# Performance work log

Hardware: AMD Instinct MI355X
Metric: run time of the kernel (lower is better)

Reference implementation:

```python
import math
import jax, jax.numpy as jnp
from jax import lax

D_MODEL = 1024
BATCH = 8
SEQ = 2048
DEPTH = 1
DEC_BATCH = 128
DEC_SEQ = 8

D_MIX = D_MODEL
D_GLA = D_MIX // 2
GLA_HEADS = 4
GLA_DV = D_GLA // GLA_HEADS
GLA_DK = GLA_DV // 2
GLA_KDIM = GLA_HEADS * GLA_DK
GLA_GATE_RANK = 16
GLA_GATE_NORM = 16.0
GLA_CHUNK = 64
D_S5 = D_MIX - D_GLA
S5_GROUP = 16
S5_GROUPS = D_S5 // S5_GROUP
S5_STATE = 64
N_META = 16
D_FF = ((-(-(8 * D_MODEL) // 3) + 255) // 256) * 256
D_IN = 2 * GLA_KDIM + 2 * D_GLA + GLA_GATE_RANK + D_S5
EPS = 1e-6


def rms_norm(x, g):
    xf = x.astype(jnp.float32)
    y = xf * lax.rsqrt(jnp.mean(xf * xf, axis=-1, keepdims=True) + EPS)
    return (y * g.astype(jnp.float32)).astype(x.dtype)


def gla_chunked(q, k, v, lg, s0, chunk):
    bsz, length, nh, dk = q.shape
    dv = v.shape[-1]
    nc = length // chunk

    def to_chunks(t):
        return t.reshape(bsz, nc, chunk, nh, t.shape[-1]).transpose(1, 0, 3, 2, 4)

    qc, kc, vc, gc = to_chunks(q), to_chunks(k), to_chunks(v), to_chunks(lg)
    b = jnp.cumsum(gc, axis=3)
    b_last = b[:, :, :, -1:, :]
    q_dec = qc * jnp.exp(b)
    k_inv = kc * jnp.exp(-b)
    k_end = kc * jnp.exp(b_last - b)
    causal = jnp.tril(jnp.ones((chunk, chunk), dtype=bool))

    def step(S, xs):
        q_i, k_i, ke_i, v_i, bl_i = xs
        att = jnp.where(causal, jnp.einsum('bhtd,bhsd->bhts', q_i, k_i), 0.0)
        o = jnp.einsum('bhts,bhsv->bhtv', att, v_i) + jnp.einsum('bhtd,bhdv->bhtv', q_i, S)
        S = jnp.exp(bl_i[..., 0, :])[..., None] * S + jnp.einsum('bhsd,bhsv->bhdv', ke_i, v_i)
        return S, o

    S, o = lax.scan(step, s0, (q_dec, k_inv, k_end, vc, b_last))
    o = o.transpose(1, 0, 3, 2, 4).reshape(bsz, length, nh, dv)
    return o, S


def s5_scan(u, h0_re, h0_im, a_re, a_im, b_re, b_im, c_re, c_im, d_skip, log_dt):
    f32 = jnp.float32
    bsz, length, _ = u.shape
    uf = u.astype(f32)
    ug = uf.reshape(bsz, length, S5_GROUPS, S5_GROUP)
    lam_re = jnp.minimum(a_re.astype(f32), -1e-4)
    lam_im = a_im.astype(f32)
    dt = jnp.exp(log_dt.astype(f32))[:, None]
    mag = jnp.exp(lam_re * dt)
    abar_re = mag * jnp.cos(lam_im * dt)
    abar_im = mag * jnp.sin(lam_im * dt)
    den = lam_re * lam_re + lam_im * lam_im
    nr, ni = abar_re - 1.0, abar_im
    f_re = (nr * lam_re + ni * lam_im) / den
    f_im = (ni * lam_re - nr * lam_im) / den
    br, bi = b_re.astype(f32), b_im.astype(f32)
    bb_re = f_re[..., None] * br - f_im[..., None] * bi
    bb_im = f_re[..., None] * bi + f_im[..., None] * br
    bu_re = jnp.einsum('blgj,gnj->blgn', ug, bb_re)
    bu_im = jnp.einsum('blgj,gnj->blgn', ug, bb_im)
    a_r = jnp.broadcast_to(abar_re, bu_re.shape)
    a_i = jnp.broadcast_to(abar_im, bu_re.shape)

    def combine(e1, e2):
        a1r, a1i, b1r, b1i = e1
        a2r, a2i, b2r, b2i = e2
        return (a2r * a1r - a2i * a1i,
                a2r * a1i + a2i * a1r,
                a2r * b1r - a2i * b1i + b2r,
                a2r * b1i + a2i * b1r + b2i)

    pr, pi, hr, hi = lax.associative_scan(combine, (a_r, a_i, bu_re, bu_im), axis=1)
    h0r = h0_re.astype(f32)[:, None]
    h0i = h0_im.astype(f32)[:, None]
    h_re = pr * h0r - pi * h0i + hr
    h_im = pr * h0i + pi * h0r + hi
    y = (jnp.einsum('gjn,blgn->blgj', c_re.astype(f32), h_re)
         - jnp.einsum('gjn,blgn->blgj', c_im.astype(f32), h_im))
    y = y.reshape(bsz, length, D_S5) + d_skip.astype(f32) * uf
    return y, h_re[:, -1], h_im[:, -1]


def hybrid_layer(x, s_gla0, s5r0, s5i0, segments,
                 g_pre_mix, w_in, w_gk2, b_gk, gla_norm,
                 s5_a_re, s5_a_im, s5_b_re, s5_b_im, s5_c_re, s5_c_im, s5_d, s5_log_dt,
                 w_s5_glu, s5_norm, w_o, g_post_mix, g_pre_ffn, w_gate, w_up, w_down, g_post_ffn):
    f32 = jnp.float32
    bsz, length, _ = x.shape
    h = rms_norm(x, g_pre_mix)
    proj = h @ w_in
    cuts = [GLA_KDIM, 2 * GLA_KDIM, 2 * GLA_KDIM + D_GLA, 2 * GLA_KDIM + 2 * D_GLA,
            2 * GLA_KDIM + 2 * D_GLA + GLA_GATE_RANK]
    q, k, v, g, gk_lr, u = jnp.split(proj, cuts, axis=-1)

    lg = jax.nn.log_sigmoid((gk_lr @ w_gk2 + b_gk).astype(f32)) / GLA_GATE_NORM
    qh = q.astype(f32).reshape(bsz, length, GLA_HEADS, GLA_DK) * (GLA_DK ** -0.5)
    kh = k.astype(f32).reshape(bsz, length, GLA_HEADS, GLA_DK)
    vh = v.astype(f32).reshape(bsz, length, GLA_HEADS, GLA_DV)
    lgh = lg.reshape(bsz, length, GLA_HEADS, GLA_DK)
    S = s_gla0.astype(f32)
    outs = []
    start = 0
    for seg_len, chunk in segments:
        o, S = gla_chunked(qh[:, start:start + seg_len], kh[:, start:start + seg_len],
                           vh[:, start:start + seg_len], lgh[:, start:start + seg_len], S, chunk)
        outs.append(o)
        start += seg_len
    o_gla = jnp.concatenate(outs, axis=1)
    o_gla = rms_norm(o_gla, gla_norm).reshape(bsz, length, D_GLA)
    o_gla = (o_gla * jax.nn.silu(g.astype(f32))).astype(x.dtype)

    y5, h_re, h_im = s5_scan(u, s5r0, s5i0, s5_a_re, s5_a_im, s5_b_re, s5_b_im,
                             s5_c_re, s5_c_im, s5_d, s5_log_dt)
    y5 = jax.nn.gelu(y5)
    y5 = y5 * jax.nn.sigmoid(y5 @ w_s5_glu.astype(f32))
    y5 = rms_norm(y5, s5_norm).astype(x.dtype)

    mix = jnp.concatenate([o_gla, y5], axis=-1) @ w_o
    x = x + rms_norm(mix, g_post_mix)

    h = rms_norm(x, g_pre_ffn)
    f = (jax.nn.silu(h @ w_gate) * (h @ w_up)) @ w_down
    x = x + rms_norm(f, g_post_ffn)
    return x, S, h_re, h_im


def setup_inputs(seed: int = 0) -> dict:
    key = jax.random.key(seed)
    ks = iter(jax.random.split(key, 40))
    nrm = lambda shape, scale: jax.random.normal(next(ks), shape, jnp.float32) * scale
    gain = lambda shape: 1.0 + nrm(shape, 0.01)
    L = DEPTH
    n_idx = jnp.arange(S5_STATE, dtype=jnp.float32)
    return {
        "x_prompt": nrm((BATCH, SEQ, D_MODEL), 1.0),
        "x_sample": nrm((DEC_BATCH, DEC_SEQ, D_MODEL), 1.0),
        "state_gla": nrm((L, DEC_BATCH, GLA_HEADS, GLA_DK, GLA_DV), 0.3),
        "state_s5_re": nrm((L, DEC_BATCH, S5_GROUPS, S5_STATE), 0.1),
        "state_s5_im": nrm((L, DEC_BATCH, S5_GROUPS, S5_STATE), 0.1),
        "meta_tokens": nrm((N_META, D_MODEL), 1.0),
        "g_pre_mix": gain((L, D_MODEL)),
        "w_in": nrm((L, D_MODEL, D_IN), D_MODEL ** -0.5),
        "w_gk2": nrm((L, GLA_GATE_RANK, GLA_KDIM), GLA_GATE_RANK ** -0.5),
        "b_gk": nrm((L, GLA_KDIM), 0.01),
        "gla_norm": gain((L, GLA_DV)),
        "s5_a_re": -0.5 + nrm((L, S5_GROUPS, S5_STATE), 0.01),
        "s5_a_im": math.pi * n_idx + nrm((L, S5_GROUPS, S5_STATE), 0.01),
        "s5_b_re": nrm((L, S5_GROUPS, S5_STATE, S5_GROUP), (2.0 * S5_GROUP) ** -0.5),
        "s5_b_im": nrm((L, S5_GROUPS, S5_STATE, S5_GROUP), (2.0 * S5_GROUP) ** -0.5),
        "s5_c_re": nrm((L, S5_GROUPS, S5_GROUP, S5_STATE), (2.0 * S5_STATE) ** -0.5),
        "s5_c_im": nrm((L, S5_GROUPS, S5_GROUP, S5_STATE), (2.0 * S5_STATE) ** -0.5),
        "s5_d": nrm((L, D_S5), 0.5),
        "s5_log_dt": jax.random.uniform(next(ks), (L, S5_GROUPS), jnp.float32,
                                         math.log(1e-3), math.log(1e-1)),
        "w_s5_glu": nrm((L, D_S5, D_S5), D_S5 ** -0.5),
        "s5_norm": gain((L, D_S5)),
        "w_o": nrm((L, D_MIX, D_MODEL), D_MIX ** -0.5),
        "g_post_mix": gain((L, D_MODEL)),
        "g_pre_ffn": gain((L, D_MODEL)),
        "w_gate": nrm((L, D_MODEL, D_FF), D_MODEL ** -0.5),
        "w_up": nrm((L, D_MODEL, D_FF), D_MODEL ** -0.5),
        "w_down": nrm((L, D_FF, D_MODEL), D_FF ** -0.5),
        "g_post_ffn": gain((L, D_MODEL)),
    }


def reference(x_prompt, x_sample, state_gla, state_s5_re, state_s5_im, meta_tokens,
              g_pre_mix, w_in, w_gk2, b_gk, gla_norm,
              s5_a_re, s5_a_im, s5_b_re, s5_b_im, s5_c_re, s5_c_im, s5_d, s5_log_dt,
              w_s5_glu, s5_norm, w_o, g_post_mix, g_pre_ffn, w_gate, w_up, w_down, g_post_ffn):
    bp, seq_p, _ = x_prompt.shape
    bs, seq_s, _ = x_sample.shape
    meta = jnp.broadcast_to(meta_tokens.astype(x_prompt.dtype)[None], (bp, N_META, D_MODEL))
    xp = jnp.concatenate([meta, x_prompt], axis=1)
    xs = x_sample
    seg_prompt = ((N_META, N_META), (seq_p, GLA_CHUNK))
    seg_sample = ((seq_s, seq_s),)
    zeros_gla = jnp.zeros((bp, GLA_HEADS, GLA_DK, GLA_DV), jnp.float32)
    zeros_s5 = jnp.zeros((bp, S5_GROUPS, S5_STATE), jnp.float32)
    gp_l, rp_l, ip_l, gs_l, rs_l, is_l = [], [], [], [], [], []
    for l in range(DEPTH):
        w = (g_pre_mix[l], w_in[l], w_gk2[l], b_gk[l], gla_norm[l],
             s5_a_re[l], s5_a_im[l], s5_b_re[l], s5_b_im[l], s5_c_re[l], s5_c_im[l],
             s5_d[l], s5_log_dt[l], w_s5_glu[l], s5_norm[l], w_o[l], g_post_mix[l],
             g_pre_ffn[l], w_gate[l], w_up[l], w_down[l], g_post_ffn[l])
        xp, sg, sr, si = hybrid_layer(xp, zeros_gla, zeros_s5, zeros_s5, seg_prompt, *w)
        gp_l.append(sg); rp_l.append(sr); ip_l.append(si)
        xs, sg, sr, si = hybrid_layer(xs, state_gla[l], state_s5_re[l], state_s5_im[l],
                                      seg_sample, *w)
        gs_l.append(sg); rs_l.append(sr); is_l.append(si)
    y_prompt = xp[:, N_META:]
    y_sample = xs
    new_gla_prompt = jnp.stack(gp_l)
    new_s5_re_prompt = jnp.stack(rp_l)
    new_s5_im_prompt = jnp.stack(ip_l)
    new_gla_sample = jnp.stack(gs_l)
    new_s5_re_sample = jnp.stack(rs_l)
    new_s5_im_sample = jnp.stack(is_l)
    return (y_prompt, y_sample, new_gla_prompt, new_s5_re_prompt, new_s5_im_prompt,
            new_gla_sample, new_s5_re_sample, new_s5_im_sample)
```

## Files before the change

### kernel.hip

```cpp
#include <hip/hip_runtime.h>
#include <hip/hip_bf16.h>
#include <hip/hip_cooperative_groups.h>
#include <cstdio>
namespace cg = cooperative_groups;

#ifndef SINGLE_LAUNCH
#define SINGLE_LAUNCH 1
#endif

#define DEVINL __device__ __forceinline__
typedef unsigned short u16;
using bf16x8 = __attribute__((ext_vector_type(8))) short;
using f32x4 = __attribute__((ext_vector_type(4))) float;

constexpr int DM = 1024;
constexpr int NB = 8, SEQ = 2048, NMETA = 16, LP = SEQ + NMETA;
constexpr int MPROMPT = NB * LP;
constexpr int SB = 128, SS = 8, MSAMPLE = SB * SS;
constexpr int M = MPROMPT + MSAMPLE;
constexpr int MT = M / 128;
constexpr int DIN = 2064;
constexpr int N1 = 2176;
constexpr int DFF = 2816;
constexpr int LDT = M + 64;
// ... 147 lines not shown
  } else {
    src = p.w_down; ld = 1024; col = n; K = DFF; dst = (u16*)(p.ws + OFF_WDT);
  }
  __syncthreads();
#pragma unroll 4
  for (int i = 0; i < 16; ++i) {
    int k = kq * 16 + i;
    float v = valid ? src[(size_t)(k0 + k) * ld + col] : 0.f;
    if (ksc) v *= ksc[k0 + k];
    if (kind == 2 && (k0 + k) >= 512) v *= p.s5_norm[k0 + k - 512];
    T[k * 65 + nl] = v * cs;
  }
  __syncthreads();
  const int n2 = tid >> 2, kseg = (tid & 3) * 16;
  unsigned w[8];
#pragma unroll
  for (int i = 0; i < 8; ++i) w[i] = pack2(T[(kseg + 2 * i) * 65 + n2], T[(kseg + 2 * i + 1) * 65 + n2]);
  uint4* d = (uint4*)(dst + (size_t)(n0 + n2) * K + k0 + kseg);
  d[0] = make_uint4(w[0], w[1], w[2], w[3]);
  d[1] = make_uint4(w[4], w[5], w[6], w[7]);
}

DEVINL void csq(float& r, float& i) { float nr = r * r - i * i, ni = 2.f * r * i; r = nr; i = ni; }

DEVINL void s5_param(const Params& p, int idx) {
  const int g = idx >> 6, n = idx & 63;
  float lre = fminf(p.a_re[idx], -1e-4f), lim = p.a_im[idx];
  float dt = expf(p.log_dt[g]);
  float mag = expf(lre * dt);
  float ar = mag * cosf(lim * dt), ai = mag * sinf(lim * dt);
  float den = lre * lre + lim * lim;
  float nr = ar - 1.f, ni = ai;
  float fr = (nr * lre + ni * lim) / den, fi = (ni * lre - nr * lim) / den;
  float* abar = (float*)(p.ws + OFF_ABAR);
  abar[idx * 2] = ar; abar[idx * 2 + 1] = ai;
  float p16r = ar, p16i = ai;
  for (int e = 0; e < 4; ++e) csq(p16r, p16i);
  float p256r = p16r, p256i = p16i;
  for (int e = 0; e < 4; ++e) csq(p256r, p256i);
  float* apw = (float*)(p.ws + OFF_APW);
  apw[idx * 4 + 0] = p256r; apw[idx * 4 + 1] = p256i;
  apw[idx * 4 + 2] = p256r * p16r - p256i * p16i; apw[idx * 4 + 3] = p256r * p16i + p256i * p16r;
  u16* bbt = (u16*)(p.ws + OFF_BBT);
  u16* ct = (u16*)(p.ws + OFF_CT);
  for (int j = 0; j < 16; ++j) {
    float br = p.b_re[(size_t)idx * 16 + j], bi = p.b_im[(size_t)idx * 16 + j];
    bbt[((size_t)g * 128 + 2 * n) * 16 + j] = f2bf(fr * br - fi * bi);
    bbt[((size_t)g * 128 + 2 * n + 1) * 16 + j] = f2bf(fr * bi + fi * br);
    ct[((size_t)g * 16 + j) * 128 + 2 * n] = f2bf(p.c_re[((size_t)g * 16 + j) * 64 + n]);
    ct[((size_t)g * 16 + j) * 128 + 2 * n + 1] = f2bf(-p.c_im[((size_t)g * 16 + j) * 64 + n]);
  }
}

template <int R>
DEVINL void xrow_prep(const Params& p, int r0) {
  const int lane = tidx() & 63;
  float4 v[R][4];
#pragma unroll
  for (int q = 0; q < R; ++q) {
    const float* x = xrow_ptr(p, r0 + q);
#pragma unroll
    for (int i = 0; i < 4; ++i) v[q][i] = *(const float4*)(x + i * 256 + lane * 4);
  }
#pragma unroll
  for (int q = 0; q < R; ++q) {
    u16* xb = (u16*)(p.ws + OFF_XB) + (size_t)(r0 + q) * DM;
    float ss = 0.f;
#pragma unroll
    for (int i = 0; i < 4; ++i) {
      const float4 a = v[q][i];
      ss += a.x * a.x + a.y * a.y + a.z * a.z + a.w * a.w;
      *(uint2*)(xb + i * 256 + lane * 4) = make_uint2(pack2(a.x, a.y), pack2(a.z, a.w));
    }
    ss = red16(ss); ss += __shfl_xor(ss, 16); ss += __shfl_xor(ss, 32);
    if (lane == 0) ((float*)(p.ws + OFF_RSTD0))[ridx(r0 + q)] = rsqrtf(ss * (1.f / DM) + EPS);
  }
}

constexpr int TR0 = 34 * 16, TR1 = 8 * 8, TR2 = 16 * 16, TR3 = 88 * 16, TR4 = 16 * 44;
constexpr int NTR = TR0 + TR1 + TR2 + TR3 + TR4;
constexpr int NXROW_ITEMS = M / 16;
constexpr int P0_ITEMS = NTR + NXROW_ITEMS + 8  ;

constexpr int NTR_A = TR0 + TR1 + TR2;
DEVINL void phase0(const Params& p, char* smem) {
  for (int it = bidx(); it < NTR_A + NXROW_ITEMS + 8; it += gridDim.x) {
    if (it < NTR_A) {
      int t = it;
      if (t < TR0) { tr_tile(p, smem, 0, t / 16, t % 16); continue; } t -= TR0;
      if (t < TR1) { tr_tile(p, smem, 1, t / 8, t % 8); continue; } t -= TR1;
      tr_tile(p, smem, 2, t / 16, t % 16);
    } else if (it < NTR_A + NXROW_ITEMS) {
      xrow_prep<4>(p, (it - NTR_A) * 16 + (tidx() >> 6) * 4);
    } else {
      s5_param(p, (it - NTR_A - NXROW_ITEMS) * 256 + tidx());
    }
  }
}
DEVINL void ffn_weight_tile(const Params& p, char* smem, int t) {
  if (t < TR3) tr_tile(p, smem, 3, t / 16, t % 16);
  else tr_tile(p, smem, 4, (t - TR3) / 44, (t - TR3) % 44);
}

DEVINL void gemm_issue0(const u16* __restrict__ A, int lda, const u16* __restrict__ Bt, int ldb,
                        int m0, int n0, int k0, char* smem, bool sync) {
  const int tid = tidx(), wid = tid >> 6;
  if (sync) __syncthreads();
#pragma unroll
  for (int i = 0; i < 4; ++i) {
    int s = i * 256 + tid, r = s >> 3, c = (s & 7) ^ ((r >> 1) & 7);
    glds16(A + (size_t)(m0 + r) * lda + k0 + c * 8, smem + i * 4096 + wid * 1024);
    glds16(Bt + (size_t)(n0 + r) * ldb + k0 + c * 8, smem + 16384 + i * 4096 + wid * 1024);
  }
}

DEVINL void gemm_loop(f32x4 (&acc)[4][4], const u16* __restrict__ A, int lda, const u16* __restrict__ Bt, int ldb,
                      int m0, int n0, int k0, int nk, char* smem, bool preissued = false) {
  const int tid = tidx(), wid = tid >> 6, lane = tid & 63;
  const int wr = wid >> 1, wc = wid & 1;
  const u16* ga[4]; const u16* gb[4];
#pragma unroll
  for (int i = 0; i < 4; ++i) {
    int s = i * 256 + tid, r = s >> 3, c = (s & 7) ^ ((r >> 1) & 7);
    ga[i] = A + (size_t)(m0 + r) * lda + k0 + c * 8;
    gb[i] = Bt + (size_t)(n0 + r) * ldb + k0 + c * 8;
  }
  const int fr = lane & 15, fq = lane >> 4;
  if (!preissued) {
    __syncthreads();
#pragma unroll
    for (int i = 0; i < 4; ++i) {
      glds16(ga[i], smem + i * 4096 + wid * 1024);
      glds16(gb[i], smem + 16384 + i * 4096 + wid * 1024);
    }
  }
  for (int kt = 0; kt < nk; ++kt) {
    asm volatile("s_waitcnt vmcnt(0)" ::: "memory");
    __syncthreads();
    char* cur = smem + (kt & 1) * 32768;
    if (kt + 1 < nk) {
      char* nxt = smem + ((kt + 1) & 1) * 32768;
#pragma unroll
      for (int i = 0; i < 4; ++i) {
        glds16(ga[i] + (kt + 1) * 64, nxt + i * 4096 + wid * 1024);
        glds16(gb[i] + (kt + 1) * 64, nxt + 16384 + i * 4096 + wid * 1024);
      }
    }
    bf16x8 af[2][4], bfr[2][4];
#pragma unroll
    for (int ks = 0; ks < 2; ++ks)
#pragma unroll
      for (int f = 0; f < 4; ++f) {
        int ra = wr * 64 + f * 16 + fr, rb = wc * 64 + f * 16 + fr;
        int ch = ks * 4 + fq;
        af[ks][f] = *(const bf16x8*)(cur + ra * 128 + ((ch ^ ((ra >> 1) & 7)) << 4));
        bfr[ks][f] = *(const bf16x8*)(cur + 16384 + rb * 128 + ((ch ^ ((rb >> 1) & 7)) << 4));
      }
    __builtin_amdgcn_sched_barrier(0);
#pragma unroll
    for (int ks = 0; ks < 2; ++ks)
#pragma unroll
      for (int mf = 0; mf < 4; ++mf)
#pragma unroll
        for (int nf = 0; nf < 4; ++nf) acc[mf][nf] = mfma16(af[ks][mf], bfr[ks][nf], acc[mf][nf]);
  }
}

DEVINL void zero_acc(f32x4 (&acc)[4][4]) {
#pragma unroll
  for (int a = 0; a < 4; ++a)
#pragma unroll
    for (int b = 0; b < 4; ++b) acc[a][b] = f32x4{0.f, 0.f, 0.f, 0.f};
}

DEVINL void row_ss_atomic(float s, float* dst) {
  s += __shfl_xor(s, 1); s += __shfl_xor(s, 2); s += __shfl_xor(s, 4); s += __shfl_xor(s, 8);
  if ((tidx() & 15) == 0) unsafeAtomicAdd(dst, s);
}

DEVINL void p1_tile(const Params& p, char* smem, int mt, int nt, bool first, bool hn, int mtn, int ntn) {
  f32x4 acc[4][4]; zero_acc(acc);
  const int m0 = mt * 128, n0 = nt * 128;
  const u16* Ap = (const u16*)(p.ws + OFF_XB); const u16* Bp = (const u16*)(p.ws + OFF_W1T);
  if (first) gemm_issue0(Ap, 1024, Bp, 1024, m0, n0, 0, smem, true);
  gemm_loop(acc, Ap, 1024, Bp, 1024, m0, n0, 0, 16, smem, true);
  const int lane = tidx() & 63, wid = tidx() >> 6, wr = wid >> 1, wc = wid & 1;
  const float* rstd0 = (const float*)(p.ws + OFF_RSTD0);
  float rsa[4][4];
#pragma unroll
  for (int mf = 0; mf < 4; ++mf)
#pragma unroll
    for (int j = 0; j < 4; ++j) rsa[mf][j] = rstd0[ridx(m0 + wr * 64 + mf * 16 + (lane >> 4) * 4) + j];
  if (hn) gemm_issue0(Ap, 1024, Bp, 1024, mtn * 128, ntn * 128, 0, smem, false);
  u16* qk = (u16*)(p.ws + OFF_QK); u16* kT = (u16*)(p.ws + OFF_KT); u16* vT = (u16*)(p.ws + OFF_VT);
  u16* gb = (u16*)(p.ws + OFF_GB); u16* ub = (u16*)(p.ws + OFF_UB); float* gk = (float*)(p.ws + OFF_GK);
#pragma unroll
  for (int mf = 0; mf < 4; ++mf) {
    const int rb = m0 + wr * 64 + mf * 16 + (lane >> 4) * 4;
    float rs[4];
#pragma unroll
    for (int j = 0; j < 4; ++j) rs[j] = rsa[mf][j];
#pragma unroll
    for (int nf = 0; nf < 4; ++nf) {
      const int col = n0 + wc * 64 + nf * 16 + (lane & 15);
      float v[4];
#pragma unroll
      for (int j = 0; j < 4; ++j) v[j] = acc[mf][nf][j] * rs[j];
      if (nt < 4) {
        store_pairs(qk, 512, rb, col, v[0], v[1], v[2], v[3]);
        if (nt >= 2) *(uint2*)(kT + (size_t)(col - 256) * LDT + rb) = make_uint2(pack2(v[0], v[1]), pack2(v[2], v[3]));
      } else if (nt < 8) {
        *(uint2*)(vT + (size_t)(col - 512) * LDT + rb) = make_uint2(pack2(v[0], v[1]), pack2(v[2], v[3]));
      } else if (nt < 12) {
        store_pairs(gb, 512, rb, col - 1024, v[0], v[1], v[2], v[3]);
      } else if (nt < 16) {
        store_pairs(ub, 512, rb, col - 1536, v[0], v[1], v[2], v[3]);
      } else if (col < 2064) {
#pragma unroll
        for (int j = 0; j < 4; ++j) gk[(size_t)(rb + j) * 16 + (col - 2048)] = v[j];
      }
    }
  }
}

DEVINL void p3_tile(const Params& p, char* smem, int mt, int nt, bool first, bool hn, int mtn, int ntn) {
  f32x4 acc[4][4]; zero_acc(acc);
  const int m0 = mt * 128, n0 = nt * 128;
  const u16* yg = (const u16*)(p.ws + OFF_YG); const u16* Bp = (const u16*)(p.ws + OFF_WGLUT);
  if (first) gemm_issue0(yg, 512, Bp, 512, m0, n0, 0, smem, true);
  gemm_loop(acc, yg, 512, Bp, 512, m0, n0, 0, 8, smem, true);
  if (hn) gemm_issue0(yg, 512, Bp, 512, mtn * 128, ntn * 128, 0, smem, false);
  const int lane = tidx() & 63, wid = tidx() >> 6, wr = wid >> 1, wc = wid & 1;
  u16* mixin = (u16*)(p.ws + OFF_MIXIN);
#pragma unroll
  for (int mf = 0; mf < 4; ++mf) {
    const int rb = m0 + wr * 64 + mf * 16 + (lane >> 4) * 4;
    float ssq[4] = {0.f, 0.f, 0.f, 0.f};
#pragma unroll
    for (int nf = 0; nf < 4; ++nf) {
      const int col = n0 + wc * 64 + nf * 16 + (lane & 15);
      float val[4];
#pragma unroll
      for (int j = 0; j < 4; ++j) {
        val[j] = bf2f(yg[(size_t)(rb + j) * 512 + col]) * sigmoidf_(acc[mf][nf][j]);
        ssq[j] += val[j] * val[j];
      }
      store_pairs(mixin, 1024, rb, 512 + col, val[0], val[1], val[2], val[3]);
    }
    {
      float* ss5p = (float*)(p.ws + OFF_SS5P);
#pragma unroll
      for (int j = 0; j < 4; ++j) {
        const float v = red16(ssq[j]);
        if ((lane & 15) == 0) ss5p[((size_t)nt * M + rb + j) * 2 + wc] = v;
      }
    }
  }
}

DEVINL void p4_tile(const Params& p, char* smem, int mt, int nt, bool first, bool hn, int mtn, int ntn) {
  f32x4 acc[4][4]; zero_acc(acc);
  const int m0 = mt * 128, n0 = nt * 128;
  const u16* mixin = (const u16*)(p.ws + OFF_MIXIN); const u16* wot = (const u16*)(p.ws + OFF_WOT);
  if (first) gemm_issue0(mixin, 1024, wot, 1024, m0, n0, 512, smem, true);
  gemm_loop(acc, mixin, 1024, wot, 1024, m0, n0, 512, 8, smem, true);
  const int lane = tidx() & 63, wid = tidx() >> 6, wr = wid >> 1, wc = wid & 1;
  {
    const int tid = tidx(), row = tid >> 1, half = tid & 1;
    const float* ss5p = (const float*)(p.ws + OFF_SS5P);
    float ssq = 0.f;
#pragma unroll
    for (int q = 0; q < 2; ++q) {
      const float2 v = *(const float2*)(ss5p + ((size_t)(half * 2 + q) * M + m0 + row) * 2);
      ssq += v.x + v.y;
    }
    ssq += lane_xor1(ssq);
    __syncthreads();
    float* rs5 = (float*)smem;
    if (half == 0) rs5[row] = rsqrtf(ssq * (1.f / 512.f) + EPS);
    __syncthreads();
#pragma unroll
    for (int mf = 0; mf < 4; ++mf) {
      const int rl = wr * 64 + mf * 16 + (lane >> 4) * 4;
#pragma unroll
      for (int j = 0; j < 4; ++j) {
        const float rs = rs5[rl + j];
#pragma unroll
        for (int nf = 0; nf < 4; ++nf) acc[mf][nf][j] *= rs;
      }
    }
  }
  gemm_loop(acc, mixin, 1024, wot, 1024, m0, n0, 0, 8, smem);
  if (hn) gemm_issue0(mixin, 1024, wot, 1024, mtn * 128, ntn * 128, 512, smem, false);
  u16* mixo = (u16*)(p.ws + OFF_MIXO);
#pragma unroll
  for (int mf = 0; mf < 4; ++mf) {
    const int rb = m0 + wr * 64 + mf * 16 + (lane >> 4) * 4;
#pragma unroll
    for (int nf = 0; nf < 4; ++nf) {
      const int col = n0 + wc * 64 + nf * 16 + (lane & 15);
      store_pairs(mixo, 1024, rb, col, acc[mf][nf][0], acc[mf][nf][1], acc[mf][nf][2], acc[mf][nf][3]);
    }
  }
}

DEVINL void p6_tile(const Params& p, char* smem, int mt, int nt, bool first, bool hn, int mtn, int ntn) {
  f32x4 acc[4][4]; zero_acc(acc);
  const int m0 = mt * 128, n0 = nt * 128;
  const u16* Ap = (const u16*)(p.ws + OFF_X1B); const u16* Bp = (const u16*)(p.ws + OFF_WGUT);
  if (first) gemm_issue0(Ap, 1024, Bp, 1024, m0, n0, 0, smem, true);
  gemm_loop(acc, Ap, 1024, Bp, 1024, m0, n0, 0, 16, smem, true);
  const int lane = tidx() & 63, wid = tidx() >> 6, wr = wid >> 1, wc = wid & 1;
  const float* rstd1 = (const float*)(p.ws + OFF_RSTD1X);
  float rsa[4][4];
#pragma unroll
  for (int mf = 0; mf < 4; ++mf)
#pragma unroll
    for (int j = 0; j < 4; ++j) rsa[mf][j] = rstd1[ridx(m0 + wr * 64 + mf * 16 + (lane >> 4) * 4) + j];
  if (hn) gemm_issue0(Ap, 1024, Bp, 1024, mtn * 128, ntn * 128, 0, smem, false);
  u16* actb = (u16*)(p.ws + OFF_ACTB);
#pragma unroll
  for (int mf = 0; mf < 4; ++mf) {
    const int rb = m0 + wr * 64 + mf * 16 + (lane >> 4) * 4;
    float rs[4];
#pragma unroll
    for (int j = 0; j < 4; ++j) rs[j] = rsa[mf][j];
#pragma unroll
    for (int nf = 0; nf < 2; ++nf) {
      const int hid = nt * 64 + wc * 32 + nf * 16 + (lane & 15);
      float a[4];
#pragma unroll
      for (int j = 0; j < 4; ++j) {
        float g = acc[mf][nf][j] * rs[j], u = acc[mf][nf + 2][j] * rs[j];
        a[j] = siluf_(g) * u;
      }
      store_pairs(actb, DFF, rb, hid, a[0], a[1], a[2], a[3]);
    }
  }
}

DEVINL void p7_tile(const Params& p, char* smem, int mt, int ntp, bool first, bool hn, int mtn, int ntpn) {
  f32x4 acc[4][4]; zero_acc(acc);
  const int khalf = ntp >> 3, nt = ntp & 7;
  const int m0 = mt * 128, n0 = nt * 128;
  const u16* Ap = (const u16*)(p.ws + OFF_ACTB); const u16* Bp = (const u16*)(p.ws + OFF_WDT);
  if (first) gemm_issue0(Ap, DFF, Bp, DFF, m0, n0, khalf * (DFF / 2), smem, true);
  gemm_loop(acc, Ap, DFF, Bp, DFF, m0, n0, khalf * (DFF / 2), 22, smem, true);
  if (hn) gemm_issue0(Ap, DFF, Bp, DFF, mtn * 128, (ntpn & 7) * 128, (ntpn >> 3) * (DFF / 2), smem, false);
  const int lane = tidx() & 63, wid = tidx() >> 6, wr = wid >> 1, wc = wid & 1;
  u16* fb = (u16*)(p.ws + (khalf ? OFF_FB1 : OFF_FB));
#pragma unroll
  for (int mf = 0; mf < 4; ++mf) {
    const int rb = m0 + wr * 64 + mf * 16 + (lane >> 4) * 4;
#pragma unroll
    for (int nf = 0; nf < 4; ++nf) {
      const int col = n0 + wc * 64 + nf * 16 + (lane & 15);
      store_pairs(fb, 1024, rb, col, acc[mf][nf][0], acc[mf][nf][1], acc[mf][nf][2], acc[mf][nf][3]);
    }
  }
}

struct ChunkInfo { int r0, T, h; };
DEVINL ChunkInfo chunk_info(int item) {
  ChunkInfo ci;
  if (item < NCH_P) {
    int bh = item / 33, c = item - bh * 33, b = bh >> 2;
    ci.h = bh & 3;
    if (c == 0) { ci.r0 = b * LP; ci.T = 16; }
    else { ci.r0 = b * LP + 16 + 64 * (c - 1); ci.T = 64; }
  } else {
    int bh = item - NCH_P, b = bh >> 2;
    ci.h = bh & 3; ci.r0 = MPROMPT + 8 * b; ci.T = 8;
  }
  return ci;
}

constexpr int G_GKL = 0, G_BC = 4096, G_TOT = 20736, G_BL = 21760, G_QD = 22016, G_KI = 31232, G_ATT = 40448, G_RED = 49664;

DEVINL void gla_prep(const Params& p, char* smem, int r0, int T, int h, float (&bcum)[16]) {
  float* gkl = (float*)(smem + G_GKL); float* Bc = (float*)(smem + G_BC);
  float* tot = (float*)(smem + G_TOT); float* bl = (float*)(smem + G_BL);
  const int tid = tidx(), lane = tid & 63, w = tid >> 6;
  const float* gk = (const float*)(p.ws + OFF_GK);
  __syncthreads();
  {
    int t = tid >> 2, c4 = (tid & 3) * 4;
    const float4 v = *(const float4*)(gk + (size_t)(r0 + t) * 16 + c4);
    *(float4*)(gkl + t * 16 + c4) = v;
  }
  float wreg[16];
#pragma unroll
  for (int r = 0; r < 16; ++r) wreg[r] = p.w_gk2[r * 256 + h * 64 + lane];
  const float bias = p.b_gk[h * 64 + lane];
  __syncthreads();
  float run = 0.f;
#pragma unroll
  for (int i = 0; i < 16; ++i) {
    const int t = 16 * w + i;
    float z = bias;
#pragma unroll
    for (int r4 = 0; r4 < 4; ++r4) {
      float4 gv = *(const float4*)(gkl + t * 16 + r4 * 4);
      z += gv.x * wreg[r4 * 4] + gv.y * wreg[r4 * 4 + 1] + gv.z * wreg[r4 * 4 + 2] + gv.w * wreg[r4 * 4 + 3];
    }
    float lg = (t < T) ? logsigf_(z) * (1.f / 16.f) : 0.f;
    run += lg;
    bcum[i] = run;
  }
  tot[w * 64 + lane] = run;
  __syncthreads();
  float off = 0.f, total = 0.f;
#pragma unroll
  for (int w2 = 0; w2 < 4; ++w2) { float v = tot[w2 * 64 + lane]; if (w2 < w) off += v; total += v; }
#pragma unroll
  for (int i = 0; i < 16; ++i) { bcum[i] += off; Bc[(16 * w + i) * 65 + lane] = bcum[i]; }
  if (w == 0) bl[lane] = total;
  __syncthreads();
}

DEVINL void gla_passA(const Params& p, char* smem, int item) {
  const ChunkInfo ci = chunk_info(item);
  const int tid = tidx(), lane = tid & 63, w = tid >> 6;
  const u16* kT = (const u16*)(p.ws + OFF_KT); const u16* vT = (const u16*)(p.ws + OFF_VT);
  bf16x8 kr[2][4], vb[2][2];
#pragma unroll
  for (int ks = 0; ks < 2; ++ks) {
    const int tb = ks * 32 + 8 * (lane >> 4);
#pragma unroll
    for (int nf = 0; nf < 2; ++nf)
      vb[ks][nf] = *(const bf16x8*)(vT + (size_t)(ci.h * 128 + 32 * w + nf * 16 + (lane & 15)) * LDT + ci.r0 + tb);
#pragma unroll
// ... 476 lines not shown
#define XB_SPIN_CAP (1u << 18)
DEVINL unsigned xb_ld(unsigned* p) { return __hip_atomic_load(p, __ATOMIC_RELAXED, __HIP_MEMORY_SCOPE_AGENT); }
DEVINL unsigned xb_add(unsigned* p, unsigned v) { return __hip_atomic_fetch_add(p, v, __ATOMIC_RELAXED, __HIP_MEMORY_SCOPE_AGENT); }
DEVINL unsigned xb_xcc_id() { return (unsigned)__builtin_amdgcn_s_getreg((3 << 11) | 20) & 0xFu; }
#define XB_SPIN(cond, bar) do { unsigned _sp = 0; while (cond) { __builtin_amdgcn_s_sleep(1); \
    if ((++_sp & 255u) == 0u) { if (xb_ld(&(bar)[XB_TMO])) break; if (_sp > XB_SPIN_CAP) { atomicAdd(&(bar)[XB_TMO], 1u); break; } } } } while (0)
struct XcdBarrier { unsigned* bar; unsigned x; unsigned nloc, nx; };
DEVINL XcdBarrier xcd_barrier_post(unsigned* bar) {
  XcdBarrier b; b.bar = bar; b.x = xb_xcc_id(); b.nloc = 0u; b.nx = 0u;
  if (tidx() == 0) (void)xb_add(&bar[XB_XCNT(b.x)], 1u);
  return b;
}
DEVINL void xcd_barrier_complete(unsigned* bar, unsigned x, unsigned& nloc, unsigned& nx) {
  const unsigned G = gridDim.x;
  unsigned sum, cnt, mine, sp = 0u;
  for (;;) {
    sum = 0u; cnt = 0u; mine = 0u;
#pragma unroll
    for (unsigned j = 0; j < 16; ++j) { const unsigned c = xb_ld(&bar[XB_XCNT(j)]); sum += c; cnt += (c > 0u) ? 1u : 0u; mine = (j == x) ? c : mine; }
    if (sum == G) break;
    __builtin_amdgcn_s_sleep(1);
    if ((++sp & 255u) == 0u) { if (xb_ld(&bar[XB_TMO])) break; if (sp > XB_SPIN_CAP) { atomicAdd(&bar[XB_TMO], 1u); break; } }
  }
  nloc = mine > 0u ? mine : 1u; nx = cnt > 0u ? cnt : 1u;
}
DEVINL void xcd_barrier(XcdBarrier& b) {
  asm volatile("s_waitcnt vmcnt(0)" ::: "memory");
  __syncthreads();
  if (tidx() == 0) {
    unsigned* bar = b.bar;
    __builtin_amdgcn_s_waitcnt(0);
    if (b.nloc == 0u) xcd_barrier_complete(bar, b.x, b.nloc, b.nx);
    const unsigned nloc = b.nloc, nx = b.nx;
    const unsigned old = xb_add(&bar[XB_XSUB(b.x)], 1u);
    const unsigned gen = old / nloc;
    if (old + 1u == (gen + 1u) * nloc) {
      __builtin_amdgcn_fence(__ATOMIC_RELEASE, "agent");
      asm volatile("s_waitcnt vmcnt(0)" ::: "memory");
      const unsigned og = xb_add(&bar[XB_TOP], 1u);
      const unsigned tg = og / nx;
      if (og + 1u == (tg + 1u) * nx) xb_add(&bar[XB_TOPGEN], 1u);
      else XB_SPIN(xb_ld(&bar[XB_TOPGEN]) == tg, bar);
      __builtin_amdgcn_fence(__ATOMIC_ACQUIRE, "agent");
      xb_add(&bar[XB_XGEN(b.x)], 1u);
      asm volatile("s_waitcnt vmcnt(0)" ::: "memory");
    } else {
      XB_SPIN(xb_ld(&bar[XB_XGEN(b.x)]) == gen, bar);
      __builtin_amdgcn_fence(__ATOMIC_ACQUIRE, "agent");
      asm volatile("s_waitcnt vmcnt(0)" ::: "memory");
    }
  }
  __syncthreads();
}

constexpr int NPHASE = 11;
constexpr int S5A_BLK = 1792 / 4;
constexpr int S5CP_BLK = 2048 / 4;
constexpr int S5CS_BLK = 4096 / 4;
constexpr int GLAB_ITEMS = 544 * 4;

DEVINL int light_index(int NT, int& nlight) {
  const int bid = bidx(), nb = gridDim.x;
  const int U = MT * NT;
  nlight = nb;
  if ((nb & 7) != 0) return bid;
  const int nbx = nb >> 3, x = bid & 7, j = bid >> 3;
  int total = 0, mine = -1;
  for (int c = 0; c < 8; ++c) {
    const int n = (int)(((long)U * (c + 1)) >> 3) - (int)(((long)U * c) >> 3);
    const int r = n % nbx;
    const int nl = (r == 0) ? nbx : nbx - r;
    if (c == x) mine = (r == 0) ? total + j : ((j >= r) ? total + (j - r) : -1);
    total += nl;
  }
  nlight = total;
  return mine;
}

template <class F>
DEVINL void gemm_phase(int NT, F&& f) {
  const int bid = bidx(), nb = gridDim.x;
  const int U = MT * NT;
  if ((nb & 7) != 0) {
    bool first = true;
    for (int t = bid; t < U; t += nb) {
      const int tn = t + nb; const bool hn = tn < U;
      f(t / NT, t % NT, first, hn, hn ? tn / NT : 0, hn ? tn % NT : 0);
      first = false;
    }
    return;
  }
  const int x = bid & 7, j = bid >> 3, nbx = nb >> 3;
  const int u0 = (int)(((long)U * x) >> 3), u1 = (int)(((long)U * (x + 1)) >> 3);
  auto decode = [&](int u, int& mt, int& nt) {
    const int band = u / (8 * MT), v = u - band * 8 * MT;
    const int w = min(8, NT - band * 8);
    mt = v / w; nt = band * 8 + v % w;
  };
  bool first = true;
  for (int u = u0 + j; u < u1; u += nbx) {
    int mt, nt, mtn = 0, ntn = 0;
    decode(u, mt, nt);
    const bool hn = (u + nbx) < u1;
    if (hn) decode(u + nbx, mtn, ntn);
    f(mt, nt, first, hn, mtn, ntn);
    first = false;
  }
}

DEVINL void run_phase(const Params& p, char* smem, int ph) {
  const int bid = bidx(), nb = gridDim.x;
  switch (ph) {
    case 0: phase0(p, smem); break;
    case 1:
      gemm_phase(17, [&](int mt, int nt, bool fi, bool hn, int mtn, int ntn) { p1_tile(p, smem, mt, nt, fi, hn, mtn, ntn); });
      break;
    case 2:
      for (int it = bid; it < NCH + S5A_BLK; it += nb) {
        if (it < S5A_BLK) { __syncthreads(); s5_passA(p, smem, it); }
        else gla_passA(p, smem, it - S5A_BLK);
      }
      break;
    case 3:
      for (int it = bid; it < S5CP_BLK + GLAB_ITEMS + S5CS_BLK; it += nb) {
        if (it < S5CP_BLK) { __syncthreads(); s5_passC_prompt(p, smem, it); }
        else if (it < S5CP_BLK + GLAB_ITEMS) gla_passB(p, it - S5CP_BLK);
        else { __syncthreads(); s5_passC_sample(p, smem, it - S5CP_BLK - GLAB_ITEMS); }
      }
      break;
    case 4:
      gemm_phase(4, [&](int mt, int nt, bool fi, bool hn, int mtn, int ntn) { p3_tile(p, smem, mt, nt, fi, hn, mtn, ntn); });
      for (int it = nb - 1 - bid; it < NCH; it += nb) gla_passC(p, smem, it);
      break;
    case 5:
      break;
    case 6:
      gemm_phase(8, [&](int mt, int nt, bool fi, bool hn, int mtn, int ntn) { p4_tile(p, smem, mt, nt, fi, hn, mtn, ntn); });
      {
        int nlight;
        const int li = light_index(8, nlight);
        if (li >= 0)
          for (int t = li; t < TR3 + TR4; t += nlight) ffn_weight_tile(p, smem, t);
      }
      break;
    case 7:
      for (int it = bid; it < M / 16; it += nb)
        for (int i = 0; i < 4; i += 2) p5_rows<2>(p, it * 16 + (tidx() >> 6) * 4 + i);
      break;
    case 8:
      gemm_phase(44, [&](int mt, int nt, bool fi, bool hn, int mtn, int ntn) { p6_tile(p, smem, mt, nt, fi, hn, mtn, ntn); });
      break;
    case 9:
      gemm_phase(16, [&](int mt, int nt, bool fi, bool hn, int mtn, int ntn) { p7_tile(p, smem, mt, nt, fi, hn, mtn, ntn); });
      break;
    case 10:
      for (int it = bid; it < M / 8; it += nb) p8_rows<2>(p, it * 8 + (tidx() >> 6) * 2);
      break;
  }
}

#if SINGLE_LAUNCH
__global__ void __launch_bounds__(256, 2) mega_kernel(Params p) {
  __shared__ __attribute__((aligned(16))) char smem[65536];
  XcdBarrier xb = xcd_barrier_post((unsigned*)(p.ws + OFF_BAR));
  if (tidx() == 0) { __builtin_amdgcn_fence(__ATOMIC_RELEASE, ""); asm volatile("s_waitcnt vmcnt(0)" ::: "memory"); }
  xcd_barrier(xb);
#pragma unroll 1
  for (int ph = 0; ph < NPHASE; ++ph) {
    if (ph == 5) continue;
    run_phase(p, smem, ph);
    if (ph + 1 < NPHASE) xcd_barrier(xb);
  }
}
#else

__global__ void __launch_bounds__(256, 2) phase_kernel(Params p, int ph) {
  __shared__ __attribute__((aligned(16))) char smem[65536];
  run_phase(p, smem, ph);
}
#endif

extern "C" void kernel_launch(void* const* d_in, const int* in_sizes, int n_in, void* d_out, int out_size,
                              void* d_ws, size_t ws_size, hipStream_t stream) {
  Params p{};
  const float** f = (const float**)&p;
  for (int i = 0; i < 28; ++i) f[i] = (const float*)d_in[i];
  p.out = (float*)d_out;
  p.ws = (char*)d_ws;
#if SINGLE_LAUNCH
  static int grid_blocks = 0;
  if (!grid_blocks) {
    int dev = 0, cus = 0, per_cu = 0;
    hipGetDevice(&dev);
    hipDeviceGetAttribute(&cus, hipDeviceAttributeMultiprocessorCount, dev);
    hipOccupancyMaxActiveBlocksPerMultiprocessor(&per_cu, mega_kernel, 256, 0);
    if (per_cu > 2) per_cu = 2;
    grid_blocks = cus * per_cu;
  }
  hipMemsetAsync((char*)d_ws + OFF_BAR, 0, XCD_BAR_WORDS * 4, stream);
  void* args[] = {&p};
  hipError_t e = hipLaunchCooperativeKernel((void*)mega_kernel, dim3(grid_blocks), dim3(256), args, 0, stream);
  if (e != hipSuccess) fprintf(stderr, "cooperative launch failed: %s (grid %d)\n", hipGetErrorString(e), grid_blocks);
#else
  for (int ph = 0; ph < NPHASE; ++ph) phase_kernel<<<512, 256, 0, stream>>>(p, ph);
#endif
}
```

Before: 852.4 us.

## Drop cross-tile GEMM prefetch and defer mix weight transposes to phase 1

Removes the scheme that issued the next tile's first K-slice loads during the current tile's epilogue. Each GEMM tile now does its own initial load after a sync, and the rstd loads move back into the epilogue. The transposes of weight matrices 1 and 2 move out of phase 0 and into phase 1, run by blocks left idle by the GEMM tile distribution. This shortens phase 0, but it exposes the pipeline fill latency at the start of every tile. The explicit vmcnt wait at the top of the k-loop is also removed, which may rely on __syncthreads for correctness of the LDS-direct loads.

```diff
diff --git a/kernel.hip b/kernel.hip
--- a/kernel.hip
+++ b/kernel.hip
@@ -253,14 +253,11 @@
 constexpr int NXROW_ITEMS = M / 16;
 constexpr int P0_ITEMS = NTR + NXROW_ITEMS + 8  ;
 
-constexpr int NTR_A = TR0 + TR1 + TR2;
+constexpr int NTR_A = TR0;
 DEVINL void phase0(const Params& p, char* smem) {
   for (int it = bidx(); it < NTR_A + NXROW_ITEMS + 8; it += gridDim.x) {
     if (it < NTR_A) {
-      int t = it;
-      if (t < TR0) { tr_tile(p, smem, 0, t / 16, t % 16); continue; } t -= TR0;
-      if (t < TR1) { tr_tile(p, smem, 1, t / 8, t % 8); continue; } t -= TR1;
-      tr_tile(p, smem, 2, t / 16, t % 16);
+      tr_tile(p, smem, 0, it / 16, it % 16);
     } else if (it < NTR_A + NXROW_ITEMS) {
       xrow_prep<4>(p, (it - NTR_A) * 16 + (tidx() >> 6) * 4);
     } else {
@@ -268,25 +265,17 @@
     }
   }
 }
+DEVINL void mix_weight_tile(const Params& p, char* smem, int t) {
+  if (t < TR1) tr_tile(p, smem, 1, t / 8, t % 8);
+  else tr_tile(p, smem, 2, (t - TR1) / 16, (t - TR1) % 16);
+}
 DEVINL void ffn_weight_tile(const Params& p, char* smem, int t) {
   if (t < TR3) tr_tile(p, smem, 3, t / 16, t % 16);
   else tr_tile(p, smem, 4, (t - TR3) / 44, (t - TR3) % 44);
 }
 
-DEVINL void gemm_issue0(const u16* __restrict__ A, int lda, const u16* __restrict__ Bt, int ldb,
-                        int m0, int n0, int k0, char* smem, bool sync) {
-  const int tid = tidx(), wid = tid >> 6;
-  if (sync) __syncthreads();
-#pragma unroll
-  for (int i = 0; i < 4; ++i) {
-    int s = i * 256 + tid, r = s >> 3, c = (s & 7) ^ ((r >> 1) & 7);
-    glds16(A + (size_t)(m0 + r) * lda + k0 + c * 8, smem + i * 4096 + wid * 1024);
-    glds16(Bt + (size_t)(n0 + r) * ldb + k0 + c * 8, smem + 16384 + i * 4096 + wid * 1024);
-  }
-}
-
 DEVINL void gemm_loop(f32x4 (&acc)[4][4], const u16* __restrict__ A, int lda, const u16* __restrict__ Bt, int ldb,
-                      int m0, int n0, int k0, int nk, char* smem, bool preissued = false) {
+                      int m0, int n0, int k0, int nk, char* smem) {
   const int tid = tidx(), wid = tid >> 6, lane = tid & 63;
   const int wr = wid >> 1, wc = wid & 1;
   const u16* ga[4]; const u16* gb[4];
@@ -297,16 +286,13 @@
     gb[i] = Bt + (size_t)(n0 + r) * ldb + k0 + c * 8;
   }
   const int fr = lane & 15, fq = lane >> 4;
-  if (!preissued) {
-    __syncthreads();
-#pragma unroll
-    for (int i = 0; i < 4; ++i) {
-      glds16(ga[i], smem + i * 4096 + wid * 1024);
-      glds16(gb[i], smem + 16384 + i * 4096 + wid * 1024);
-    }
+  __syncthreads();
+#pragma unroll
+  for (int i = 0; i < 4; ++i) {
+    glds16(ga[i], smem + i * 4096 + wid * 1024);
+    glds16(gb[i], smem + 16384 + i * 4096 + wid * 1024);
   }
   for (int kt = 0; kt < nk; ++kt) {
-    asm volatile("s_waitcnt vmcnt(0)" ::: "memory");
     __syncthreads();
     char* cur = smem + (kt & 1) * 32768;
     if (kt + 1 < nk) {
@@ -349,20 +335,12 @@
   if ((tidx() & 15) == 0) unsafeAtomicAdd(dst, s);
 }
 
-DEVINL void p1_tile(const Params& p, char* smem, int mt, int nt, bool first, bool hn, int mtn, int ntn) {
+DEVINL void p1_tile(const Params& p, char* smem, int mt, int nt) {
   f32x4 acc[4][4]; zero_acc(acc);
   const int m0 = mt * 128, n0 = nt * 128;
-  const u16* Ap = (const u16*)(p.ws + OFF_XB); const u16* Bp = (const u16*)(p.ws + OFF_W1T);
-  if (first) gemm_issue0(Ap, 1024, Bp, 1024, m0, n0, 0, smem, true);
-  gemm_loop(acc, Ap, 1024, Bp, 1024, m0, n0, 0, 16, smem, true);
+  gemm_loop(acc, (const u16*)(p.ws + OFF_XB), 1024, (const u16*)(p.ws + OFF_W1T), 1024, m0, n0, 0, 16, smem);
   const int lane = tidx() & 63, wid = tidx() >> 6, wr = wid >> 1, wc = wid & 1;
   const float* rstd0 = (const float*)(p.ws + OFF_RSTD0);
-  float rsa[4][4];
-#pragma unroll
-  for (int mf = 0; mf < 4; ++mf)
-#pragma unroll
-    for (int j = 0; j < 4; ++j) rsa[mf][j] = rstd0[ridx(m0 + wr * 64 + mf * 16 + (lane >> 4) * 4) + j];
-  if (hn) gemm_issue0(Ap, 1024, Bp, 1024, mtn * 128, ntn * 128, 0, smem, false);
   u16* qk = (u16*)(p.ws + OFF_QK); u16* kT = (u16*)(p.ws + OFF_KT); u16* vT = (u16*)(p.ws + OFF_VT);
   u16* gb = (u16*)(p.ws + OFF_GB); u16* ub = (u16*)(p.ws + OFF_UB); float* gk = (float*)(p.ws + OFF_GK);
 #pragma unroll
@@ -370,7 +348,7 @@
     const int rb = m0 + wr * 64 + mf * 16 + (lane >> 4) * 4;
     float rs[4];
 #pragma unroll
-    for (int j = 0; j < 4; ++j) rs[j] = rsa[mf][j];
+    for (int j = 0; j < 4; ++j) rs[j] = rstd0[ridx(rb) + j];
 #pragma unroll
     for (int nf = 0; nf < 4; ++nf) {
       const int col = n0 + wc * 64 + nf * 16 + (lane & 15);
@@ -394,13 +372,11 @@
   }
 }
 
-DEVINL void p3_tile(const Params& p, char* smem, int mt, int nt, bool first, bool hn, int mtn, int ntn) {
+DEVINL void p3_tile(const Params& p, char* smem, int mt, int nt) {
   f32x4 acc[4][4]; zero_acc(acc);
   const int m0 = mt * 128, n0 = nt * 128;
-  const u16* yg = (const u16*)(p.ws + OFF_YG); const u16* Bp = (const u16*)(p.ws + OFF_WGLUT);
-  if (first) gemm_issue0(yg, 512, Bp, 512, m0, n0, 0, smem, true);
-  gemm_loop(acc, yg, 512, Bp, 512, m0, n0, 0, 8, smem, true);
-  if (hn) gemm_issue0(yg, 512, Bp, 512, mtn * 128, ntn * 128, 0, smem, false);
+  const u16* yg = (const u16*)(p.ws + OFF_YG);
+  gemm_loop(acc, yg, 512, (const u16*)(p.ws + OFF_WGLUT), 512, m0, n0, 0, 8, smem);
   const int lane = tidx() & 63, wid = tidx() >> 6, wr = wid >> 1, wc = wid & 1;
   u16* mixin = (u16*)(p.ws + OFF_MIXIN);
 #pragma unroll
@@ -429,12 +405,11 @@
   }
 }
 
-DEVINL void p4_tile(const Params& p, char* smem, int mt, int nt, bool first, bool hn, int mtn, int ntn) {
+DEVINL void p4_tile(const Params& p, char* smem, int mt, int nt) {
   f32x4 acc[4][4]; zero_acc(acc);
   const int m0 = mt * 128, n0 = nt * 128;
   const u16* mixin = (const u16*)(p.ws + OFF_MIXIN); const u16* wot = (const u16*)(p.ws + OFF_WOT);
-  if (first) gemm_issue0(mixin, 1024, wot, 1024, m0, n0, 512, smem, true);
-  gemm_loop(acc, mixin, 1024, wot, 1024, m0, n0, 512, 8, smem, true);
+  gemm_loop(acc, mixin, 1024, wot, 1024, m0, n0, 512, 8, smem);
   const int lane = tidx() & 63, wid = tidx() >> 6, wr = wid >> 1, wc = wid & 1;
   {
     const int tid = tidx(), row = tid >> 1, half = tid & 1;
@@ -462,7 +437,6 @@
     }
   }
   gemm_loop(acc, mixin, 1024, wot, 1024, m0, n0, 0, 8, smem);
-  if (hn) gemm_issue0(mixin, 1024, wot, 1024, mtn * 128, ntn * 128, 512, smem, false);
   u16* mixo = (u16*)(p.ws + OFF_MIXO);
 #pragma unroll
   for (int mf = 0; mf < 4; ++mf) {
@@ -475,27 +449,19 @@
   }
 }
 
-DEVINL void p6_tile(const Params& p, char* smem, int mt, int nt, bool first, bool hn, int mtn, int ntn) {
+DEVINL void p6_tile(const Params& p, char* smem, int mt, int nt) {
   f32x4 acc[4][4]; zero_acc(acc);
   const int m0 = mt * 128, n0 = nt * 128;
-  const u16* Ap = (const u16*)(p.ws + OFF_X1B); const u16* Bp = (const u16*)(p.ws + OFF_WGUT);
-  if (first) gemm_issue0(Ap, 1024, Bp, 1024, m0, n0, 0, smem, true);
-  gemm_loop(acc, Ap, 1024, Bp, 1024, m0, n0, 0, 16, smem, true);
+  gemm_loop(acc, (const u16*)(p.ws + OFF_X1B), 1024, (const u16*)(p.ws + OFF_WGUT), 1024, m0, n0, 0, 16, smem);
   const int lane = tidx() & 63, wid = tidx() >> 6, wr = wid >> 1, wc = wid & 1;
   const float* rstd1 = (const float*)(p.ws + OFF_RSTD1X);
-  float rsa[4][4];
-#pragma unroll
-  for (int mf = 0; mf < 4; ++mf)
-#pragma unroll
-    for (int j = 0; j < 4; ++j) rsa[mf][j] = rstd1[ridx(m0 + wr * 64 + mf * 16 + (lane >> 4) * 4) + j];
-  if (hn) gemm_issue0(Ap, 1024, Bp, 1024, mtn * 128, ntn * 128, 0, smem, false);
   u16* actb = (u16*)(p.ws + OFF_ACTB);
 #pragma unroll
   for (int mf = 0; mf < 4; ++mf) {
     const int rb = m0 + wr * 64 + mf * 16 + (lane >> 4) * 4;
     float rs[4];
 #pragma unroll
-    for (int j = 0; j < 4; ++j) rs[j] = rsa[mf][j];
+    for (int j = 0; j < 4; ++j) rs[j] = rstd1[ridx(rb) + j];
 #pragma unroll
     for (int nf = 0; nf < 2; ++nf) {
       const int hid = nt * 64 + wc * 32 + nf * 16 + (lane & 15);
@@ -510,14 +476,11 @@
   }
 }
 
-DEVINL void p7_tile(const Params& p, char* smem, int mt, int ntp, bool first, bool hn, int mtn, int ntpn) {
+DEVINL void p7_tile(const Params& p, char* smem, int mt, int ntp) {
   f32x4 acc[4][4]; zero_acc(acc);
   const int khalf = ntp >> 3, nt = ntp & 7;
   const int m0 = mt * 128, n0 = nt * 128;
-  const u16* Ap = (const u16*)(p.ws + OFF_ACTB); const u16* Bp = (const u16*)(p.ws + OFF_WDT);
-  if (first) gemm_issue0(Ap, DFF, Bp, DFF, m0, n0, khalf * (DFF / 2), smem, true);
-  gemm_loop(acc, Ap, DFF, Bp, DFF, m0, n0, khalf * (DFF / 2), 22, smem, true);
-  if (hn) gemm_issue0(Ap, DFF, Bp, DFF, mtn * 128, (ntpn & 7) * 128, (ntpn >> 3) * (DFF / 2), smem, false);
+  gemm_loop(acc, (const u16*)(p.ws + OFF_ACTB), DFF, (const u16*)(p.ws + OFF_WDT), DFF, m0, n0, khalf * (DFF / 2), 22, smem);
   const int lane = tidx() & 63, wid = tidx() >> 6, wr = wid >> 1, wc = wid & 1;
   u16* fb = (u16*)(p.ws + (khalf ? OFF_FB1 : OFF_FB));
 #pragma unroll
@@ -1160,29 +1123,15 @@
   const int bid = bidx(), nb = gridDim.x;
   const int U = MT * NT;
   if ((nb & 7) != 0) {
-    bool first = true;
-    for (int t = bid; t < U; t += nb) {
-      const int tn = t + nb; const bool hn = tn < U;
-      f(t / NT, t % NT, first, hn, hn ? tn / NT : 0, hn ? tn % NT : 0);
-      first = false;
-    }
+    for (int t = bid; t < U; t += nb) f(t / NT, t % NT);
     return;
   }
   const int x = bid & 7, j = bid >> 3, nbx = nb >> 3;
   const int u0 = (int)(((long)U * x) >> 3), u1 = (int)(((long)U * (x + 1)) >> 3);
-  auto decode = [&](int u, int& mt, int& nt) {
+  for (int u = u0 + j; u < u1; u += nbx) {
     const int band = u / (8 * MT), v = u - band * 8 * MT;
     const int w = min(8, NT - band * 8);
-    mt = v / w; nt = band * 8 + v % w;
-  };
-  bool first = true;
-  for (int u = u0 + j; u < u1; u += nbx) {
-    int mt, nt, mtn = 0, ntn = 0;
-    decode(u, mt, nt);
-    const bool hn = (u + nbx) < u1;
-    if (hn) decode(u + nbx, mtn, ntn);
-    f(mt, nt, first, hn, mtn, ntn);
-    first = false;
+    f(v / w, band * 8 + v % w);
   }
 }
 
@@ -1191,7 +1140,13 @@
   switch (ph) {
     case 0: phase0(p, smem); break;
     case 1:
-      gemm_phase(17, [&](int mt, int nt, bool fi, bool hn, int mtn, int ntn) { p1_tile(p, smem, mt, nt, fi, hn, mtn, ntn); });
+      gemm_phase(17, [&](int mt, int nt) { p1_tile(p, smem, mt, nt); });
+      {
+        int nlight;
+        const int li = light_index(17, nlight);
+        if (li >= 0)
+          for (int t = li; t < TR1 + TR2; t += nlight) mix_weight_tile(p, smem, t);
+      }
       break;
     case 2:
       for (int it = bid; it < NCH + S5A_BLK; it += nb) {
@@ -1207,13 +1162,13 @@
       }
       break;
     case 4:
-      gemm_phase(4, [&](int mt, int nt, bool fi, bool hn, int mtn, int ntn) { p3_tile(p, smem, mt, nt, fi, hn, mtn, ntn); });
+      gemm_phase(4, [&](int mt, int nt) { p3_tile(p, smem, mt, nt); });
       for (int it = nb - 1 - bid; it < NCH; it += nb) gla_passC(p, smem, it);
       break;
     case 5:
       break;
     case 6:
-      gemm_phase(8, [&](int mt, int nt, bool fi, bool hn, int mtn, int ntn) { p4_tile(p, smem, mt, nt, fi, hn, mtn, ntn); });
+      gemm_phase(8, [&](int mt, int nt) { p4_tile(p, smem, mt, nt); });
       {
         int nlight;
         const int li = light_index(8, nlight);
@@ -1226,10 +1181,10 @@
         for (int i = 0; i < 4; i += 2) p5_rows<2>(p, it * 16 + (tidx() >> 6) * 4 + i);
       break;
     case 8:
-      gemm_phase(44, [&](int mt, int nt, bool fi, bool hn, int mtn, int ntn) { p6_tile(p, smem, mt, nt, fi, hn, mtn, ntn); });
+      gemm_phase(44, [&](int mt, int nt) { p6_tile(p, smem, mt, nt); });
       break;
     case 9:
-      gemm_phase(16, [&](int mt, int nt, bool fi, bool hn, int mtn, int ntn) { p7_tile(p, smem, mt, nt, fi, hn, mtn, ntn); });
+      gemm_phase(16, [&](int mt, int nt) { p7_tile(p, smem, mt, nt); });
       break;
     case 10:
       for (int it = bid; it < M / 8; it += nb) p8_rows<2>(p, it * 8 + (tidx() >> 6) * 2);
```

After: 841.7 us. No clear change (-1.3%).
